# Kernel optimization log

Hardware: AMD Instinct MI355X
Metric: run time of the kernel (lower is better)

Reference implementation:

```python
"""Hybrid bidirectional encoder layer (DEPTH layers) applied to two request groups with shared weights.

Per layer (sandwich RMSNorm + adaLN shift/scale/gate from the conditioning vector c around every sub-layer):
  1. half-step SwiGLU FFN (residual weight 1/2)
  2. parallel token mixing on one normalised input: ONE combined input projection whose columns are split into
     [MLA q-latent | MLA kv-latent | MLA shared rotary key | RG-LRU x-branch | RG-LRU gelu-gate branch |
      attention merge gate | LRU merge gate]; branch A = multi-head latent attention (bidirectional),
     branch B = centred short conv + bidirectional RG-LRU; each branch projected to D_MODEL, merged by
     per-channel sigmoid gates, then ONE output projection
  3. half-step SwiGLU FFN (residual weight 1/2)
Inputs : x_prompt (BATCH, SEQ, D_MODEL), x_sample (DEC_BATCH, DEC_SEQ, D_MODEL),
         c_prompt (BATCH, D_MODEL), c_sample (DEC_BATCH, D_MODEL), weights stacked over DEPTH.
Outputs: (y_prompt (BATCH, SEQ, D_MODEL), y_sample (DEC_BATCH, DEC_SEQ, D_MODEL)).
"""
import jax, jax.numpy as jnp
from jax import lax

D_MODEL = 1024
BATCH = 16
SEQ = 2048
DEPTH = 1
DEC_BATCH = 16
DEC_SEQ = 4096

N_HEADS = 8
QK_NOPE_DIM = 64
QK_ROPE_DIM = 32
QK_DIM = QK_NOPE_DIM + QK_ROPE_DIM
V_HEAD_DIM = 64
Q_LORA_RANK = 256
KV_LORA_RANK = 128
ATTN_WIDTH = N_HEADS * V_HEAD_DIM
ROPE_THETA = 10000.0
Q_BLOCK = 128
LRU_WIDTH = D_MODEL
LRU_BLOCKS = 8
LRU_BLOCK_DIM = LRU_WIDTH // LRU_BLOCKS
CONV_WIDTH = 4
LRU_C = 8.0
N_DIRECTIONS = 2
D_FF = 2816
FFN_RESIDUAL = 0.5
N_SUBLAYERS = 3
EPS = 1e-6
SPLIT_POINTS = (
    Q_LORA_RANK,
    Q_LORA_RANK + KV_LORA_RANK,
    Q_LORA_RANK + KV_LORA_RANK + QK_ROPE_DIM,
    Q_LORA_RANK + KV_LORA_RANK + QK_ROPE_DIM + LRU_WIDTH,
    Q_LORA_RANK + KV_LORA_RANK + QK_ROPE_DIM + 2 * LRU_WIDTH,
    Q_LORA_RANK + KV_LORA_RANK + QK_ROPE_DIM + 2 * LRU_WIDTH + D_MODEL,
)
COMBINED_WIDTH = Q_LORA_RANK + KV_LORA_RANK + QK_ROPE_DIM + 2 * LRU_WIDTH + 2 * D_MODEL


def rmsnorm(x, g):
    xf = x.astype(jnp.float32)
    y = xf * lax.rsqrt(jnp.mean(xf * xf, axis=-1, keepdims=True) + EPS)
    return (y * g.astype(jnp.float32)).astype(x.dtype)


def rope_tables(seq_len):
    inv = 1.0 / (ROPE_THETA ** (jnp.arange(0, QK_ROPE_DIM, 2, dtype=jnp.float32) / QK_ROPE_DIM))
    ang = jnp.arange(seq_len, dtype=jnp.float32)[:, None] * inv[None, :]
    return jnp.cos(ang), jnp.sin(ang)


def apply_rope(x, cos, sin):
    x1, x2 = jnp.split(x.astype(jnp.float32), 2, axis=-1)
    c = cos[None, :, None, :]
    s = sin[None, :, None, :]
    return jnp.concatenate([x1 * c - x2 * s, x2 * c + x1 * s], axis=-1).astype(x.dtype)


def swiglu(h, w_gu, w_down):
    g, u = jnp.split(h @ w_gu, 2, axis=-1)
    return (jax.nn.silu(g) * u) @ w_down


def bidir_attention(q, k, v):
    b, s = q.shape[0], q.shape[1]
    nb = s // Q_BLOCK
    qb = q.reshape(b, nb, Q_BLOCK, N_HEADS, QK_DIM).transpose(1, 0, 2, 3, 4)
    scale = QK_DIM ** -0.5

    def one_block(qblk):
        sc = jnp.einsum("bqhd,bkhd->bhqk", qblk, k, preferred_element_type=jnp.float32) * scale
        p = jax.nn.softmax(sc, axis=-1)
        return jnp.einsum("bhqk,bkhd->bqhd", p.astype(v.dtype), v)

    o = lax.map(one_block, qb)
    return o.transpose(1, 0, 2, 3, 4).reshape(b, s, ATTN_WIDTH)


def mla_branch(c_q, c_kv, k_rope, cos, sin, g_q_norm, g_kv_norm, w_q_b, w_kv_b, w_attn_o):
    b, s = c_q.shape[0], c_q.shape[1]
    q = (rmsnorm(c_q, g_q_norm) @ w_q_b).reshape(b, s, N_HEADS, QK_DIM)
    q = jnp.concatenate([q[..., :QK_NOPE_DIM], apply_rope(q[..., QK_NOPE_DIM:], cos, sin)], axis=-1)
    kv = (rmsnorm(c_kv, g_kv_norm) @ w_kv_b).reshape(b, s, N_HEADS, QK_NOPE_DIM + V_HEAD_DIM)
    k_nope, v = kv[..., :QK_NOPE_DIM], kv[..., QK_NOPE_DIM:]
    k_r = apply_rope(k_rope[:, :, None, :], cos, sin)
    k = jnp.concatenate([k_nope, jnp.broadcast_to(k_r, (b, s, N_HEADS, QK_ROPE_DIM))], axis=-1)
    return bidir_attention(q, k, v) @ w_attn_o


def centred_depthwise_conv(x, w, bias):
    s = x.shape[1]
    left = (CONV_WIDTH - 1) // 2
    right = CONV_WIDTH - 1 - left
    xp = jnp.pad(x, ((0, 0), (left, right), (0, 0)))
    out = bias + xp[:, 0:s, :] * w[0]
    for j in range(1, CONV_WIDTH):
        out = out + xp[:, j:j + s, :] * w[j]
    return out


def block_diag_linear(x, w, bias):
    b, s = x.shape[0], x.shape[1]
    xb = x.reshape(b, s, LRU_BLOCKS, LRU_BLOCK_DIM)
    return jnp.einsum("bsnd,nde->bsne", xb, w).reshape(b, s, LRU_WIDTH) + bias


def rglru_direction(x, w_a, b_a, w_i, b_i, lam, reverse):
    r = jax.nn.sigmoid(block_diag_linear(x, w_a, b_a).astype(jnp.float32))
    i = jax.nn.sigmoid(block_diag_linear(x, w_i, b_i).astype(jnp.float32))
    log_a = -LRU_C * r * jax.nn.softplus(-lam.astype(jnp.float32))
    a = jnp.exp(log_a)
    u = jnp.sqrt(-jnp.expm1(2.0 * log_a)) * (i * x.astype(jnp.float32))

    def combine(e1, e2):
        a1, b1 = e1
        a2, b2 = e2
        return a1 * a2, a2 * b1 + b2

    _, h = lax.associative_scan(combine, (a, u), axis=1, reverse=reverse)
    return h


def encoder_layer(x, c, cos, sin, w_ada, b_ada, g_pre, g_post, w_ffn1_gu, w_ffn1_down, w_in,
                  g_q_norm, g_kv_norm, w_q_b, w_kv_b, w_attn_o, conv_w, conv_b,
                  lru_w_a, lru_b_a, lru_w_i, lru_b_i, lru_lambda, w_lru_o, w_out,
                  w_ffn2_gu, w_ffn2_down):
    b = x.shape[0]
    mod = (jax.nn.silu(c) @ w_ada + b_ada).reshape(b, N_SUBLAYERS, 3, D_MODEL)
    shift = mod[:, :, 0, None, :]
    scl = mod[:, :, 1, None, :]
    gate = mod[:, :, 2, None, :]

    h = rmsnorm(x, g_pre[0]) * (1.0 + scl[:, 0]) + shift[:, 0]
    f = rmsnorm(swiglu(h, w_ffn1_gu, w_ffn1_down), g_post[0])
    x = x + FFN_RESIDUAL * gate[:, 0] * f

    h = rmsnorm(x, g_pre[1]) * (1.0 + scl[:, 1]) + shift[:, 1]
    z = h @ w_in
    c_q, c_kv, k_rope, x_lru, y_lru, g_att, g_lru = jnp.split(z, SPLIT_POINTS, axis=-1)
    o_att = mla_branch(c_q, c_kv, k_rope, cos, sin, g_q_norm, g_kv_norm, w_q_b, w_kv_b, w_attn_o)
    xc = centred_depthwise_conv(x_lru, conv_w, conv_b)
    h_lru = (rglru_direction(xc, lru_w_a[0], lru_b_a[0], lru_w_i[0], lru_b_i[0], lru_lambda[0], False)
             + rglru_direction(xc, lru_w_a[1], lru_b_a[1], lru_w_i[1], lru_b_i[1], lru_lambda[1], True))
    o_lru = (h_lru.astype(x.dtype) * jax.nn.gelu(y_lru)) @ w_lru_o
    merged = jax.nn.sigmoid(g_att) * o_att + jax.nn.sigmoid(g_lru) * o_lru
    m = rmsnorm(merged @ w_out, g_post[1])
    x = x + gate[:, 1] * m

    h = rmsnorm(x, g_pre[2]) * (1.0 + scl[:, 2]) + shift[:, 2]
    f = rmsnorm(swiglu(h, w_ffn2_gu, w_ffn2_down), g_post[2])
    return x + FFN_RESIDUAL * gate[:, 2] * f


def setup_inputs(seed: int = 0) -> dict:
    key = jax.random.key(seed)
    ks = jax.random.split(key, 32)
    f32 = jnp.float32

    def normal(k, shape, scale):
        return jax.random.normal(k, shape, f32) * scale

    u = jax.random.uniform(ks[24], (DEPTH, N_DIRECTIONS, LRU_WIDTH), f32, minval=0.9, maxval=0.999)
    a_base = u ** (1.0 / LRU_C)
    lru_lambda = jnp.log(a_base) - jnp.log1p(-a_base)
    return {
        "x_prompt": normal(ks[0], (BATCH, SEQ, D_MODEL), 1.0),
        "x_sample": normal(ks[1], (DEC_BATCH, DEC_SEQ, D_MODEL), 1.0),
        "c_prompt": normal(ks[2], (BATCH, D_MODEL), 1.0),
        "c_sample": normal(ks[3], (DEC_BATCH, D_MODEL), 1.0),
        "w_ada": normal(ks[4], (DEPTH, D_MODEL, N_SUBLAYERS * 3 * D_MODEL), 0.5 * D_MODEL ** -0.5),
        "b_ada": normal(ks[5], (DEPTH, N_SUBLAYERS * 3 * D_MODEL), 0.02),
        "g_pre": 1.0 + normal(ks[6], (DEPTH, N_SUBLAYERS, D_MODEL), 0.05),
        "g_post": 1.0 + normal(ks[7], (DEPTH, N_SUBLAYERS, D_MODEL), 0.05),
        "w_ffn1_gu": normal(ks[8], (DEPTH, D_MODEL, 2 * D_FF), D_MODEL ** -0.5),
        "w_ffn1_down": normal(ks[9], (DEPTH, D_FF, D_MODEL), D_FF ** -0.5),
        "w_in": normal(ks[10], (DEPTH, D_MODEL, COMBINED_WIDTH), D_MODEL ** -0.5),
        "g_q_norm": 1.0 + normal(ks[11], (DEPTH, Q_LORA_RANK), 0.05),
        "g_kv_norm": 1.0 + normal(ks[12], (DEPTH, KV_LORA_RANK), 0.05),
        "w_q_b": normal(ks[13], (DEPTH, Q_LORA_RANK, N_HEADS * QK_DIM), Q_LORA_RANK ** -0.5),
        "w_kv_b": normal(ks[14], (DEPTH, KV_LORA_RANK, N_HEADS * (QK_NOPE_DIM + V_HEAD_DIM)), KV_LORA_RANK ** -0.5),
        "w_attn_o": normal(ks[15], (DEPTH, ATTN_WIDTH, D_MODEL), ATTN_WIDTH ** -0.5),
        "conv_w": normal(ks[16], (DEPTH, CONV_WIDTH, LRU_WIDTH), CONV_WIDTH ** -0.5),
        "conv_b": normal(ks[17], (DEPTH, LRU_WIDTH), 0.02),
        "lru_w_a": normal(ks[18], (DEPTH, N_DIRECTIONS, LRU_BLOCKS, LRU_BLOCK_DIM, LRU_BLOCK_DIM), LRU_BLOCK_DIM ** -0.5),
        "lru_b_a": normal(ks[19], (DEPTH, N_DIRECTIONS, LRU_WIDTH), 0.1),
        "lru_w_i": normal(ks[20], (DEPTH, N_DIRECTIONS, LRU_BLOCKS, LRU_BLOCK_DIM, LRU_BLOCK_DIM), LRU_BLOCK_DIM ** -0.5),
        "lru_b_i": normal(ks[21], (DEPTH, N_DIRECTIONS, LRU_WIDTH), 0.1),
        "lru_lambda": lru_lambda,
        "w_lru_o": normal(ks[22], (DEPTH, LRU_WIDTH, D_MODEL), LRU_WIDTH ** -0.5),
        "w_out": normal(ks[23], (DEPTH, D_MODEL, D_MODEL), D_MODEL ** -0.5),
        "w_ffn2_gu": normal(ks[25], (DEPTH, D_MODEL, 2 * D_FF), D_MODEL ** -0.5),
        "w_ffn2_down": normal(ks[26], (DEPTH, D_FF, D_MODEL), D_FF ** -0.5),
    }


def reference(x_prompt, x_sample, c_prompt, c_sample, w_ada, b_ada, g_pre, g_post, w_ffn1_gu,
              w_ffn1_down, w_in, g_q_norm, g_kv_norm, w_q_b, w_kv_b, w_attn_o, conv_w, conv_b,
              lru_w_a, lru_b_a, lru_w_i, lru_b_i, lru_lambda, w_lru_o, w_out, w_ffn2_gu, w_ffn2_down):
    cos_p, sin_p = rope_tables(x_prompt.shape[1])
    cos_s, sin_s = rope_tables(x_sample.shape[1])
    y_prompt = x_prompt
    y_sample = x_sample
    for l in range(DEPTH):
        layer_params = (w_ada[l], b_ada[l], g_pre[l], g_post[l], w_ffn1_gu[l], w_ffn1_down[l], w_in[l],
                        g_q_norm[l], g_kv_norm[l], w_q_b[l], w_kv_b[l], w_attn_o[l], conv_w[l], conv_b[l],
                        lru_w_a[l], lru_b_a[l], lru_w_i[l], lru_b_i[l], lru_lambda[l], w_lru_o[l], w_out[l],
                        w_ffn2_gu[l], w_ffn2_down[l])
        y_prompt = encoder_layer(y_prompt, c_prompt, cos_p, sin_p, *layer_params)
        y_sample = encoder_layer(y_sample, c_sample, cos_s, sin_s, *layer_params)
    return (y_prompt, y_sample)
```

## Files before the change

kernel.hip:

```cpp
#include <hip/hip_runtime.h>
#include <hip/hip_cooperative_groups.h>
#include <cstdio>
#include <cstdint>
namespace cg = cooperative_groups;
#ifndef MK_SP2_ALL
#define MK_SP2_ALL false
#endif

#define LAS __attribute__((address_space(3)))
typedef unsigned short bf16_t;
typedef short bf16x8 __attribute__((ext_vector_type(8)));
typedef short v4i16_t __attribute__((ext_vector_type(4)));
typedef float f32x4 __attribute__((ext_vector_type(4)));
typedef float f32x2 __attribute__((ext_vector_type(2)));
typedef unsigned u32x4 __attribute__((ext_vector_type(4)));
typedef unsigned u32x2 __attribute__((ext_vector_type(2)));

constexpr int D = 1024, DFF = 2816, TP = 32768, TS = 65536, T = TP + TS, SP = 2048, SS = 4096;
constexpr int NQ = 768, NKV = 512;
constexpr float EPS = 1e-6f;
constexpr int NTHREADS = 512, NWAVES = 8;

constexpr size_t KiB = 1024, MiB = 1024 * 1024;
constexpr size_t WS_WGU1 = 0, WS_WDN1 = 11 * MiB, WS_WINA = 16 * MiB + 512 * KiB, WS_WINB = 21 * MiB + 512 * KiB, WS_WQKV = 25 * MiB + 512 * KiB,
                 WS_WAO = 27 * MiB, WS_WLO = 28 * MiB, WS_WOUT = 30 * MiB, WS_WGU2 = 32 * MiB, WS_WDN2 = 43 * MiB, WS_WG = 48 * MiB + 512 * KiB,
                 WS_MOD = 49 * MiB + 512 * KiB, WS_ROPE = 50 * MiB + 768 * KiB, WS_STATS = 51 * MiB + 256 * KiB, WS_KR = 52 * MiB;
constexpr size_t WS_H = 64 * MiB, WS_F = 256 * MiB, WS_BIG = 448 * MiB;
constexpr size_t WS_ZQ = WS_BIG, WS_XL = WS_BIG + 96 * MiB, WS_GY = WS_BIG + 288 * MiB, WS_ACT = WS_BIG, WS_END = 976 * MiB;
constexpr int LDS_BYTES = 139264;

struct Params { const float* in[27]; float* out; unsigned char* ws; int ph_lo, ph_hi; };

typedef __bf16 bf16x2_t __attribute__((ext_vector_type(2)));
__device__ __forceinline__ unsigned pk_bf16(float lo, float hi) { const f32x2 v = {lo, hi}; const bf16x2_t b = __builtin_convertvector(v, bf16x2_t); return __builtin_bit_cast(unsigned, b); }
__device__ __forceinline__ float lo_bf(unsigned w) { return __uint_as_float(w << 16); }
__device__ __forceinline__ float hi_bf(unsigned w) { return __uint_as_float(w & 0xffff0000u); }
__device__ __forceinline__ float bf2f(bf16_t h) { return __uint_as_float((unsigned)h << 16); }
__device__ __forceinline__ float fexp(float x) { return __builtin_amdgcn_exp2f(x * 1.4426950408889634f); }
__device__ __forceinline__ float fsigmoid(float x) { return __builtin_amdgcn_rcpf(1.0f + fexp(-x)); }
__device__ __forceinline__ float fsilu(float x) { return x * fsigmoid(x); }
__device__ __forceinline__ float fgelu(float x) { return x * fsigmoid(1.5957691216057308f * (x + 0.044715f * x * x * x)); }
__device__ __forceinline__ float wave_sum(float v) {
#pragma unroll
    for (int o = 1; o < 64; o <<= 1) v += __shfl_xor(v, o);
    return v;
}
__device__ __forceinline__ int row_batch(int row) { return row < TP ? (row >> 11) : 16 + ((row - TP) >> 12); }
__device__ __forceinline__ int row_pos(int row) { return row < TP ? (row & (SP - 1)) : ((row - TP) & (SS - 1)); }

namespace pg8 {
constexpr int BM = 256, BK = 64, HALF = 128, HTB = HALF * BK * 2, STAGE_BYTES = 8 * HTB, NXCD = 8, WGM = 8;
__host__ __device__ __forceinline__ int lds_byte(int r, int c) { const int st = (r >> 4) * 2 + (c >> 5), rr = r & 15, cc = c & 31, ob = rr * 64 + cc * 2; return st * 1024 + (ob ^ (((ob >> 9) & 1) << 5)); }
__host__ __device__ __forceinline__ void stage_rc(int b, int& R, int& C) { const int st = b / 1024, sb = b % 1024, swz = sb ^ (((sb >> 9) & 1) << 5); R = (st >> 1) * 16 + swz / 64; C = (st & 1) * 32 + (swz % 64) / 2; }
__host__ __device__ __forceinline__ int perm32(int rho) { const int n = rho >> 4, i = rho & 15; return 8 * (i >> 2) + 4 * n + (i & 3); }

struct Unit { int pm, pn; };
struct Gemm { const bf16_t* A; const bf16_t* Bt; int lda, K; };

struct StaticOrder {
    int nM, nN, nwg, G, c;
    __device__ void init(int M, int N, int G_, int c_) { nM = M / BM; nN = N / BM; nwg = nM * nN; G = G_; c = c_; }
    __device__ bool next(int i, Unit& u) const {
        const long L = (long)i * G + c; if (L >= nwg) return false;
        int wgid = (int)L; { const int q = nwg / NXCD, r = nwg % NXCD, xcd = wgid % NXCD, off = wgid / NXCD; wgid = (xcd < r ? xcd * (q + 1) : r * (q + 1) + (xcd - r) * q) + off; }
        const int nig = WGM * nN, gid = wgid / nig, fm = gid * WGM, gsz = (nM - fm) < WGM ? (nM - fm) : WGM;
        u.pm = fm + ((wgid % nig) % gsz); u.pn = (wgid % nig) / gsz; return true;
    }
};

template <class Epi, bool SP2 = false>
__device__ __forceinline__ void gemm_phase(LAS unsigned char* lds, const Gemm g, const StaticOrder& S, const Epi& E) {
    const int tid = threadIdx.x, wid = __builtin_amdgcn_readfirstlane(tid >> 6), lane = tid & 63, wr = wid >> 2, wc = wid & 3, fr = lane & 15, fq = lane >> 4;
    const int K = g.K, nt = K / BK, lda = g.lda;
    unsigned voffA[2], voffB[2];
#pragma unroll
    for (int i = 0; i < 2; ++i) { int R, C; stage_rc(tid * 16 + i * 8192, R, C); const int Rb = Epi::PERM ? ((R & ~31) + perm32(R & 31)) : R;
        voffA[i] = (unsigned)(R * lda + C) * 2u; voffB[i] = (unsigned)(Rb * K + C) * 2u; }
    const size_t kstep = (size_t)(BK * 2);
    const size_t hstepA = (size_t)HALF * lda * 2, hstepB = (size_t)HALF * K * 2;
    const size_t tstepA = 2 * hstepA, tstepB = 2 * hstepB;
    const unsigned ldsw = (unsigned)wid * 1024u;
    const int aoff = lds_byte(wr * 64 + fr, fq * 8), boff = lds_byte(wc * 32 + fr, fq * 8);
#define PG8_SA(b, h) (((b) * 2 + (h)) * HTB)
#define PG8_SB(b, h) ((4 + (b) * 2 + (h)) * HTB)
#define PG8_STAGE(bufoff, gbase, voff) do { _Pragma("unroll") for (int _i = 0; _i < 2; ++_i) \
        __builtin_amdgcn_global_load_lds((const unsigned*)((const char*)(gbase) + (voff)[_i]), (LAS unsigned*)(lds + (bufoff) + ldsw + _i * 8192), 16, 0, 0); } while (0)
#define PG8_LDA(dst, b, h) do { _Pragma("unroll") for (int m = 0; m < 4; ++m) _Pragma("unroll") for (int k = 0; k < 2; ++k) dst[m][k] = *(const LAS bf16x8*)(lds + PG8_SA(b, h) + aoff + m * 2048 + k * 1024); } while (0)
#define PG8_LDB(dst, b, h) do { _Pragma("unroll") for (int n = 0; n < 2; ++n) _Pragma("unroll") for (int k = 0; k < 2; ++k) dst[n][k] = *(const LAS bf16x8*)(lds + PG8_SB(b, h) + boff + n * 2048 + k * 1024); } while (0)
#define PG8_MMA(ai, bj, At, Bt) do { __builtin_amdgcn_s_setprio(1); _Pragma("unroll") for (int m = 0; m < 4; ++m) _Pragma("unroll") for (int n = 0; n < 2; ++n) _Pragma("unroll") for (int k = 0; k < 2; ++k) \
        acc[ai][bj][m][n] = __builtin_amdgcn_mfma_f32_16x16x32_bf16(Bt[n][k], At[m][k], acc[ai][bj][m][n], 0, 0, 0); __builtin_amdgcn_s_setprio(0); } while (0)
#define PG8_WAIT_V(n) asm volatile("s_waitcnt vmcnt(" #n ")" ::: "memory")
#define PG8_WAIT_L(n) asm volatile("s_waitcnt lgkmcnt(" #n ")" ::: "memory")
#define PG8_BAR __builtin_amdgcn_s_barrier()
#define PG8_SCHED __builtin_amdgcn_sched_barrier(0)
    Unit cur, nxt; int ui = 0;
    if (!S.next(0, cur)) return;
    f32x4 acc[2][2][4][2];
#pragma unroll
    for (int a = 0; a < 2; ++a)
#pragma unroll
        for (int b = 0; b < 2; ++b)
#pragma unroll
            for (int m = 0; m < 4; ++m)
#pragma unroll
                for (int n = 0; n < 2; ++n) acc[a][b][m][n] = (f32x4){0.f, 0.f, 0.f, 0.f};
    bf16x8 At[4][2], B0[2][2], B1[2][2];
    const char* cA = (const char*)g.A + (size_t)cur.pm * tstepA; const char* cB = (const char*)g.Bt + (size_t)cur.pn * tstepB;
    if constexpr (SP2) {
        PG8_STAGE(PG8_SB(0, 0), cB, voffB); PG8_STAGE(PG8_SB(0, 1), cB + hstepB, voffB); PG8_STAGE(PG8_SA(0, 0), cA, voffA); PG8_STAGE(PG8_SA(0, 1), cA + hstepA, voffA);
        if (wr == 1) PG8_BAR;
        PG8_WAIT_V(2); PG8_BAR;
        PG8_STAGE(PG8_SB(1, 0), cB + kstep, voffB); PG8_STAGE(PG8_SA(1, 0), cA + kstep, voffA); PG8_STAGE(PG8_SB(1, 1), cB + hstepB + kstep, voffB);
        PG8_WAIT_V(6); PG8_BAR;
    } else {
    PG8_STAGE(PG8_SB(0, 0), cB, voffB); PG8_STAGE(PG8_SA(0, 0), cA, voffA); PG8_STAGE(PG8_SB(0, 1), cB + hstepB, voffB); PG8_STAGE(PG8_SA(0, 1), cA + hstepA, voffA);
    if (wr == 1) PG8_BAR;
    PG8_WAIT_V(4); PG8_BAR;
    PG8_STAGE(PG8_SB(1, 0), cB + kstep, voffB); PG8_STAGE(PG8_SA(1, 0), cA + kstep, voffA); PG8_STAGE(PG8_SB(1, 1), cB + hstepB + kstep, voffB);
    PG8_WAIT_V(6); PG8_BAR;
    }
    for (;;) {
        const bool has_next = S.next(ui + 1, nxt);
        const char* nA = has_next ? (const char*)g.A + (size_t)nxt.pm * tstepA : cA; const char* nB = has_next ? (const char*)g.Bt + (size_t)nxt.pn * tstepB : cB;
        for (int t = 0; t < nt; t += 2) {
            const bool last = (t == nt - 2);
            const char* a1 = cA + (size_t)(t + 1) * kstep;
            const char* a2 = last ? nA : cA + (size_t)(t + 2) * kstep; const char* b2 = last ? nB : cB + (size_t)(t + 2) * kstep;
            const char* a3 = a2 + kstep; const char* b3 = b2 + kstep;
            if constexpr (SP2) {
            PG8_LDB(B0, 0, 0); PG8_LDB(B1, 0, 1); PG8_SCHED; PG8_LDA(At, 0, 0); PG8_STAGE(PG8_SA(1, 1), a1 + hstepA, voffA);
            PG8_WAIT_V(8); PG8_WAIT_L(0); PG8_BAR; PG8_MMA(0, 0, At, B0); PG8_MMA(0, 1, At, B1); PG8_BAR; PG8_SCHED;
            PG8_LDA(At, 0, 1); PG8_STAGE(PG8_SB(0, 0), b2, voffB); PG8_STAGE(PG8_SB(0, 1), b2 + hstepB, voffB); PG8_STAGE(PG8_SA(0, 0), a2, voffA);
            PG8_WAIT_V(8); PG8_WAIT_L(0); PG8_BAR; PG8_MMA(1, 0, At, B0); PG8_MMA(1, 1, At, B1); PG8_BAR; PG8_SCHED;
            PG8_LDB(B0, 1, 0); PG8_LDB(B1, 1, 1); PG8_SCHED; PG8_LDA(At, 1, 0); PG8_STAGE(PG8_SA(0, 1), a2 + hstepA, voffA);
            PG8_WAIT_V(8); PG8_WAIT_L(0); PG8_BAR; PG8_MMA(0, 0, At, B0); PG8_MMA(0, 1, At, B1); PG8_BAR; PG8_SCHED;
            PG8_LDA(At, 1, 1); PG8_STAGE(PG8_SB(1, 0), b3, voffB); PG8_STAGE(PG8_SB(1, 1), b3 + hstepB, voffB); PG8_STAGE(PG8_SA(1, 0), a3, voffA);
            PG8_WAIT_V(8); PG8_WAIT_L(0); PG8_BAR; PG8_MMA(1, 0, At, B0); PG8_MMA(1, 1, At, B1); PG8_BAR; PG8_SCHED;
            } else {
            PG8_LDB(B0, 0, 0); PG8_SCHED; PG8_LDA(At, 0, 0); PG8_STAGE(PG8_SA(1, 1), a1 + hstepA, voffA);
            PG8_WAIT_L(8); PG8_BAR; PG8_WAIT_L(0); PG8_MMA(0, 0, At, B0); PG8_BAR; PG8_SCHED;
            PG8_LDB(B1, 0, 1); PG8_STAGE(PG8_SB(0, 0), b2, voffB);
            PG8_BAR; PG8_WAIT_L(0); PG8_MMA(0, 1, At, B1); PG8_BAR;
            PG8_LDA(At, 0, 1); PG8_STAGE(PG8_SA(0, 0), a2, voffA);
            PG8_BAR; PG8_WAIT_L(0); PG8_MMA(1, 0, At, B0); PG8_BAR; PG8_SCHED;
            PG8_STAGE(PG8_SB(0, 1), b2 + hstepB, voffB);
            PG8_WAIT_V(6); PG8_BAR; PG8_MMA(1, 1, At, B1); PG8_BAR;
            PG8_LDB(B0, 1, 0); PG8_SCHED; PG8_LDA(At, 1, 0); PG8_STAGE(PG8_SA(0, 1), a2 + hstepA, voffA);
            PG8_WAIT_L(8); PG8_BAR; PG8_WAIT_L(0); PG8_MMA(0, 0, At, B0); PG8_BAR; PG8_SCHED;
            PG8_LDB(B1, 1, 1); PG8_STAGE(PG8_SB(1, 0), b3, voffB);
            PG8_BAR; PG8_WAIT_L(0); PG8_MMA(0, 1, At, B1); PG8_BAR;
            PG8_LDA(At, 1, 1); PG8_STAGE(PG8_SA(1, 0), a3, voffA);
            PG8_BAR; PG8_WAIT_L(0); PG8_MMA(1, 0, At, B0); PG8_BAR; PG8_SCHED;
            PG8_STAGE(PG8_SB(1, 1), b3 + hstepB, voffB);
            PG8_WAIT_V(6); PG8_BAR; PG8_MMA(1, 1, At, B1); PG8_BAR;
            }
        }
        if constexpr (SP2) { if (wr == 0) PG8_BAR; }
        { int el; asm volatile("v_mbcnt_lo_u32_b32 %0, -1, 0\n\tv_mbcnt_hi_u32_b32 %0, -1, %0" : "=v"(el)); E(acc, cur, wr, wc, el & 15, el >> 4); }
        if (!has_next) break;
#pragma unroll
        for (int a = 0; a < 2; ++a)
#pragma unroll
            for (int b = 0; b < 2; ++b)
#pragma unroll
                for (int m = 0; m < 4; ++m)
#pragma unroll
                    for (int n = 0; n < 2; ++n) acc[a][b][m][n] = (f32x4){0.f, 0.f, 0.f, 0.f};
        cur = nxt; cA = nA; cB = nB; ++ui;
        if constexpr (SP2) { if (wr == 1) PG8_BAR; }
    }
    PG8_WAIT_V(0);
    if constexpr (!SP2) { if (wr == 0) PG8_BAR; }
    PG8_BAR;
#undef PG8_SA
#undef PG8_SB
#undef PG8_STAGE
#undef PG8_LDA
#undef PG8_LDB
#undef PG8_MMA
// ... 443 lines not shown
#pragma unroll
                        for (int j = 0; j < 4; ++j) { const float h = hl[j] + pl[j] * cin;
                            HF[(size_t)(row0 + t0 + 16 * mt + 4 * g + j) * D + ch] = (bf16_t)(pk_bf16(h, 0.f) & 0xffffu); }
                    }
                } else {
#pragma unroll
                    for (int mt = 3; mt >= 0; --mt) {
                        float P = 1.f, Hh = 0.f, pl[4], hl[4];
#pragma unroll
                        for (int j = 3; j >= 0; --j) { Hh = aa[mt][j] * Hh + ai[mt][j]; P *= aa[mt][j]; hl[j] = Hh; pl[j] = P; }
                        float A = P, Hs = Hh;
                        { const float A1 = __shfl_down(A, 16), H1 = __shfl_down(Hs, 16); if (g <= 2) { Hs = A * H1 + Hs; A = A * A1; } }
                        { const float A2 = __shfl_down(A, 32), H2 = __shfl_down(Hs, 32); if (g <= 1) { Hs = A * H2 + Hs; A = A * A2; } }
                        float Aex = __shfl_down(A, 16), Hex = __shfl_down(Hs, 16); if (g == 3) { Aex = 1.f; Hex = 0.f; }
                        const float cin = Aex * carry + Hex;
                        const float At = __shfl(A, lc), Ht = __shfl(Hs, lc);
                        carry = At * carry + Ht;
#pragma unroll
                        for (int j = 0; j < 4; ++j) { const float h = hl[j] + pl[j] * cin;
                            const size_t off = (size_t)(row0 + t0 + 16 * mt + 4 * g + j) * D + ch;
                            const float o = (hfv[mt][j] + h) * gyv[mt][j];
                            GY[off] = (bf16_t)(pk_bf16(o, 0.f) & 0xffffu); }
                    }
                }
            }
        }
        __syncthreads();
    }
}

constexpr int AK_PITCH = 208, AV_PITCH = 160, AK_BYTES = 64 * AK_PITCH, AV_BYTES = 64 * AV_PITCH, ABUF = AK_BYTES + AV_BYTES;
__device__ __forceinline__ void phase_attn(const Params& p, LAS unsigned char* lds) {
    const int tid = threadIdx.x, lane = tid & 63, wave = __builtin_amdgcn_readfirstlane(tid >> 6), g = lane >> 4, lc = lane & 15;
    const bf16_t* Q = (const bf16_t*)(p.ws + WS_F); const bf16_t* KN = (const bf16_t*)(p.ws + WS_XL); const bf16_t* V = KN + (size_t)T * NKV;
    const bf16_t* KR = (const bf16_t*)(p.ws + WS_KR); bf16_t* O = (bf16_t*)(p.ws + WS_ZQ);
    const float csc = 0.10206207261596577f * 1.4426950408889634f;
    const int srow = tid >> 3, sch = tid & 7;
    const int rrow = (tid & 255) >> 2, rch = tid & 3;
    const int vtr = (4 * g + (lc >> 2)) * AV_PITCH + (4 * (lc & 3)) * 2;
    for (int unit = blockIdx.x; unit < 3072; unit += gridDim.x) {
        int gb, h, qt, S, row0;
        if (unit < 2048) { gb = 16 + (unit >> 7); h = (unit & 127) >> 4; qt = unit & 15; S = SS; row0 = TP + (gb - 16) * SS; }
        else { const int u2 = unit - 2048; gb = u2 >> 6; h = (u2 & 63) >> 3; qt = u2 & 7; S = SP; row0 = gb * SP; }
        const int nkt = S >> 6;
        const int qrow = row0 + 256 * qt + 32 * wave;
        bf16x8 qf[2][3];
#pragma unroll
        for (int q2 = 0; q2 < 2; ++q2)
#pragma unroll
            for (int ks = 0; ks < 3; ++ks) qf[q2][ks] = *(const bf16x8*)(Q + (size_t)(qrow + 16 * q2 + lc) * NQ + 96 * h + 32 * ks + 8 * g);
#pragma unroll
        for (int q2 = 0; q2 < 2; ++q2) {
            const int pos = row_pos(qrow + 16 * q2 + lc), i0 = 8 * (g & 1);
            const float* rc = (const float*)(p.ws + WS_ROPE) + pos * 16 + i0; const float* rsn = rc + SS * 16;
            const f32x4 c0 = *(const f32x4*)rc, c1 = *(const f32x4*)(rc + 4), s0 = *(const f32x4*)rsn, s1 = *(const f32x4*)(rsn + 4);
            const float cc[8] = {c0.x, c0.y, c0.z, c0.w, c1.x, c1.y, c1.z, c1.w}, sn[8] = {s0.x, s0.y, s0.z, s0.w, s1.x, s1.y, s1.z, s1.w};
            const u32x4 mine = __builtin_bit_cast(u32x4, qf[q2][2]);
            u32x4 oth; oth.x = __shfl_xor(mine.x, 32); oth.y = __shfl_xor(mine.y, 32); oth.z = __shfl_xor(mine.z, 32); oth.w = __shfl_xor(mine.w, 32);
            const float xm[8] = {lo_bf(mine.x), hi_bf(mine.x), lo_bf(mine.y), hi_bf(mine.y), lo_bf(mine.z), hi_bf(mine.z), lo_bf(mine.w), hi_bf(mine.w)};
            const float xo[8] = {lo_bf(oth.x), hi_bf(oth.x), lo_bf(oth.y), hi_bf(oth.y), lo_bf(oth.z), hi_bf(oth.z), lo_bf(oth.w), hi_bf(oth.w)};
            float o[8];
#pragma unroll
            for (int e = 0; e < 8; ++e) o[e] = g < 2 ? (xm[e] * cc[e] - xo[e] * sn[e]) : (xm[e] * cc[e] + xo[e] * sn[e]);
            u32x4 w; w.x = pk_bf16(o[0], o[1]); w.y = pk_bf16(o[2], o[3]); w.z = pk_bf16(o[4], o[5]); w.w = pk_bf16(o[6], o[7]);
            qf[q2][2] = __builtin_bit_cast(bf16x8, w);
        }
        f32x4 oacc[4][2];
#pragma unroll
        for (int dt = 0; dt < 4; ++dt) { oacc[dt][0] = (f32x4){0.f, 0.f, 0.f, 0.f}; oacc[dt][1] = (f32x4){0.f, 0.f, 0.f, 0.f}; }
        float mrun[2] = {-1e30f, -1e30f}, lrun[2] = {0.f, 0.f};
        u32x4 gk, gr, gv;
        gk = *(const u32x4*)(KN + (size_t)(row0 + srow) * NKV + 64 * h + 8 * sch);
        gv = *(const u32x4*)(V + (size_t)(row0 + srow) * NKV + 64 * h + 8 * sch);
        gr = *(const u32x4*)(KR + (size_t)(row0 + rrow) * 32 + 8 * rch);
        __syncthreads();
        *(LAS u32x4*)(lds + srow * AK_PITCH + sch * 16) = gk;
        *(LAS u32x4*)(lds + AK_BYTES + srow * AV_PITCH + sch * 16) = gv;
        if (tid < 256) *(LAS u32x4*)(lds + rrow * AK_PITCH + 128 + rch * 16) = gr;
        __syncthreads();
        for (int kt = 0; kt < nkt; ++kt) {
            LAS unsigned char* kb = lds + (kt & 1) * ABUF; LAS unsigned char* vb = kb + AK_BYTES;
            LAS unsigned char* nb = lds + ((kt + 1) & 1) * ABUF;
            const bool more = kt + 1 < nkt;
            if (more) { const int kr0 = row0 + 64 * (kt + 1);
                gk = *(const u32x4*)(KN + (size_t)(kr0 + srow) * NKV + 64 * h + 8 * sch);
                gv = *(const u32x4*)(V + (size_t)(kr0 + srow) * NKV + 64 * h + 8 * sch);
                gr = *(const u32x4*)(KR + (size_t)(kr0 + rrow) * 32 + 8 * rch); }
            f32x4 sacc[4][2];
#pragma unroll
            for (int k4 = 0; k4 < 4; ++k4) { sacc[k4][0] = (f32x4){0.f, 0.f, 0.f, 0.f}; sacc[k4][1] = (f32x4){0.f, 0.f, 0.f, 0.f}; }
#pragma unroll
            for (int ks = 0; ks < 3; ++ks)
#pragma unroll
                for (int k4 = 0; k4 < 4; ++k4) { const bf16x8 kf = *(const LAS bf16x8*)(kb + (16 * k4 + lc) * AK_PITCH + (32 * ks + 8 * g) * 2);
                    sacc[k4][0] = __builtin_amdgcn_mfma_f32_16x16x32_bf16(kf, qf[0][ks], sacc[k4][0], 0, 0, 0);
                    sacc[k4][1] = __builtin_amdgcn_mfma_f32_16x16x32_bf16(kf, qf[1][ks], sacc[k4][1], 0, 0, 0); }
            bf16x8 pf[2][2];
#pragma unroll
            for (int q2 = 0; q2 < 2; ++q2) {
                float mx = sacc[0][q2][0];
#pragma unroll
                for (int k4 = 0; k4 < 4; ++k4)
#pragma unroll
                    for (int j = 0; j < 4; ++j) mx = fmaxf(mx, sacc[k4][q2][j]);
                mx = fmaxf(mx, __shfl_xor(mx, 16)); mx = fmaxf(mx, __shfl_xor(mx, 32));
                const float mnew = fmaxf(mrun[q2], mx * csc);
                const float alpha = __builtin_amdgcn_exp2f(mrun[q2] - mnew);
                mrun[q2] = mnew;
                float ps = 0.f; float pv[4][4];
#pragma unroll
                for (int k4 = 0; k4 < 4; ++k4)
#pragma unroll
                    for (int j = 0; j < 4; ++j) { const float e = __builtin_amdgcn_exp2f(sacc[k4][q2][j] * csc - mnew); pv[k4][j] = e; ps += e; }
                lrun[q2] = lrun[q2] * alpha + ps;
#pragma unroll
                for (int dt = 0; dt < 4; ++dt) oacc[dt][q2] *= alpha;
#pragma unroll
                for (int kk = 0; kk < 2; ++kk) {
                    u32x4 w; w.x = pk_bf16(pv[2 * kk][0], pv[2 * kk][1]); w.y = pk_bf16(pv[2 * kk][2], pv[2 * kk][3]);
                    w.z = pk_bf16(pv[2 * kk + 1][0], pv[2 * kk + 1][1]); w.w = pk_bf16(pv[2 * kk + 1][2], pv[2 * kk + 1][3]);
                    pf[q2][kk] = __builtin_bit_cast(bf16x8, w);
                }
            }
#pragma unroll
            for (int kk = 0; kk < 2; ++kk)
#pragma unroll
                for (int dt = 0; dt < 4; ++dt) {
                    const v4i16_t lo = __builtin_amdgcn_ds_read_tr16_b64_v4i16((LAS v4i16_t*)(vb + vtr + (32 * kk) * AV_PITCH + 32 * dt));
                    const v4i16_t hi = __builtin_amdgcn_ds_read_tr16_b64_v4i16((LAS v4i16_t*)(vb + vtr + (32 * kk + 16) * AV_PITCH + 32 * dt));
                    const bf16x8 vf = {lo[0], lo[1], lo[2], lo[3], hi[0], hi[1], hi[2], hi[3]};
                    oacc[dt][0] = __builtin_amdgcn_mfma_f32_16x16x32_bf16(vf, pf[0][kk], oacc[dt][0], 0, 0, 0);
                    oacc[dt][1] = __builtin_amdgcn_mfma_f32_16x16x32_bf16(vf, pf[1][kk], oacc[dt][1], 0, 0, 0);
                }
            if (more) {
                *(LAS u32x4*)(nb + srow * AK_PITCH + sch * 16) = gk;
                *(LAS u32x4*)(nb + AK_BYTES + srow * AV_PITCH + sch * 16) = gv;
                if (tid < 256) *(LAS u32x4*)(nb + rrow * AK_PITCH + 128 + rch * 16) = gr;
            }
            __syncthreads();
        }
#pragma unroll
        for (int q2 = 0; q2 < 2; ++q2) {
            float l = lrun[q2]; l += __shfl_xor(l, 16); l += __shfl_xor(l, 32);
            const float inv = 1.0f / l;
#pragma unroll
            for (int dt = 0; dt < 4; ++dt) { const f32x4 o = oacc[dt][q2] * inv;
                u32x2 w; w.x = pk_bf16(o[0], o[1]); w.y = pk_bf16(o[2], o[3]);
                *(u32x2*)(O + (size_t)(qrow + 16 * q2 + lc) * 512 + 64 * h + 16 * dt + 4 * g) = w; }
        }
    }
    __syncthreads();
}

constexpr int NPHASES = 16;
__global__ void __launch_bounds__(NTHREADS, 2) mega_fwd(Params p) {
    extern __shared__ __attribute__((aligned(16))) unsigned char lds_raw[];
    LAS unsigned char* lds = (LAS unsigned char*)lds_raw;
    cg::grid_group grid = cg::this_grid();
    unsigned char* ws = p.ws;
    const int G = gridDim.x, bid = blockIdx.x;
    bf16_t* Hb = (bf16_t*)(ws + WS_H); bf16_t* Fb = (bf16_t*)(ws + WS_F); bf16_t* ACT = (bf16_t*)(ws + WS_ACT);
    bf16_t* ZQ = (bf16_t*)(ws + WS_ZQ); bf16_t* XL = (bf16_t*)(ws + WS_XL); bf16_t* GY = (bf16_t*)(ws + WS_GY);
#ifndef TESTPH
#define TESTPH -1
#endif
#define IN(k) ((TESTPH < 0 || (k) == TESTPH) && p.ph_lo <= (k) && (k) < p.ph_hi)
#define SEAM(k) do { if (IN(k) && IN((k) + 1)) { __builtin_amdgcn_fence(__ATOMIC_RELEASE, "agent"); asm volatile("s_waitcnt vmcnt(0) lgkmcnt(0)" ::: "memory"); \
        grid.sync(); __builtin_amdgcn_fence(__ATOMIC_ACQUIRE, "agent"); asm volatile("s_waitcnt vmcnt(0) lgkmcnt(0)" ::: "memory"); } } while (0)
    if (IN(0)) phase_prep(p, lds);
    SEAM(0);
    if (IN(1)) phase_rows<false, true>(p, 0, 0, 0.f, true);
    SEAM(1);
#define FFN_PHASES(ffn, pb) do { \
        if (IN(pb)) { \
            pg8::Gemm g{Hb, (const bf16_t*)(ws + ((ffn) ? WS_WGU2 : WS_WGU1)), D, D}; pg8::StaticOrder S; S.init(T, 2 * DFF, G, bid); \
            pg8::EpiSwiglu E{ACT, DFF}; \
            GEMM_PHASE(pg8::EpiSwiglu, lds, g, S, E); \
        } \
        SEAM(pb); \
        if (IN((pb) + 1)) { \
            pg8::Gemm g{ACT, (const bf16_t*)(ws + ((ffn) ? WS_WDN2 : WS_WDN1)), DFF, DFF}; pg8::StaticOrder S; S.init(T, D, G, bid); \
            pg8::EpiAct<0> E{Fb, D, 0}; \
            GEMM_PHASE(pg8::EpiAct<0>, lds, g, S, E); \
        } \
        SEAM((pb) + 1); } while (0)
    FFN_PHASES(0, 2);
        if (IN(4)) phase_rows<true, true>(p, 0, 1, 0.5f, true);
        SEAM(4);
        if (IN(5)) {
            pg8::Gemm g{Hb, (const bf16_t*)(ws + WS_WINA), D, D}; pg8::StaticOrder S; S.init(T, 2560, G, bid);
            pg8::EpiWinA E{ZQ, XL, GY};
            GEMM_PHASE(pg8::EpiWinA, lds, g, S, E);
        }
        SEAM(5);
        if (IN(6)) { phase_stats(p); phase_lru(p, lds); }
        SEAM(6);
        if (IN(7)) {
            pg8::Gemm g{ZQ, (const bf16_t*)(ws + WS_WQKV), 512, 384}; pg8::StaticOrder S; S.init(T, 1792, G, bid);
            pg8::EpiQKV E{Fb, XL, (const float*)(ws + WS_STATS)};
            GEMM_PHASE2(pg8::EpiQKV, lds, g, S, E);
        }
        SEAM(7);
        if (IN(8)) phase_attn(p, lds);
        SEAM(8);
        if (IN(9)) {
            pg8::Gemm g{Hb, (const bf16_t*)(ws + WS_WINB), D, D}; pg8::StaticOrder S; S.init(T, 2048, G, bid);
            pg8::EpiWinB E{Fb, XL};
            GEMM_PHASE(pg8::EpiWinB, lds, g, S, E);
        }
        SEAM(9);
        if (IN(10)) {
            { pg8::Gemm g{ZQ, (const bf16_t*)(ws + WS_WAO), 512, 512}; pg8::StaticOrder S; S.init(T, D, G, bid);
              pg8::EpiGate<false> E{Fb, nullptr, Fb};
              GEMM_PHASE(pg8::EpiGate<false>, lds, g, S, E); }
            { pg8::Gemm g{GY, (const bf16_t*)(ws + WS_WLO), D, D}; pg8::StaticOrder S; S.init(T, D, G, bid);
              pg8::EpiGate<true> E{XL, Fb, XL};
              GEMM_PHASE(pg8::EpiGate<true>, lds, g, S, E); }
        }
        SEAM(10);
        if (IN(11)) {
            pg8::Gemm g{XL, (const bf16_t*)(ws + WS_WOUT), D, D}; pg8::StaticOrder S; S.init(T, D, G, bid);
            pg8::EpiAct<0> E{Fb, D, 0};
            GEMM_PHASE(pg8::EpiAct<0>, lds, g, S, E);
        }
        SEAM(11);
        if (IN(12)) phase_rows<true, true>(p, 1, 2, 1.0f, false);
        SEAM(12);
    FFN_PHASES(1, 13);
    if (IN(15)) phase_rows<true, false>(p, 2, 0, 0.5f, false);
#undef IN
#undef SEAM
}

extern "C" void kernel_launch(void* const* d_in, const int* in_sizes, int n_in, void* d_out, int out_size, void* d_ws, size_t ws_size, hipStream_t stream) {
    static int grid = 0;
    if (grid == 0) {
        if (n_in != 27 || out_size != T * D || ws_size < WS_END) { fprintf(stderr, "kernel_launch: unexpected shapes: n_in %d out %d ws %zu (need >= %zu)\n", n_in, out_size, ws_size, (size_t)WS_END); grid = -1; return; }
        int dev = 0, cus = 0, per_cu = 0;
        (void)hipGetDevice(&dev);
        (void)hipDeviceGetAttribute(&cus, hipDeviceAttributeMultiprocessorCount, dev);
        if (hipFuncSetAttribute((const void*)mega_fwd, hipFuncAttributeMaxDynamicSharedMemorySize, LDS_BYTES) != hipSuccess) { fprintf(stderr, "kernel_launch: hipFuncSetAttribute failed\n"); grid = -1; return; }
        if (hipOccupancyMaxActiveBlocksPerMultiprocessor(&per_cu, (const void*)mega_fwd, NTHREADS, LDS_BYTES) != hipSuccess || per_cu < 1) { fprintf(stderr, "kernel_launch: occupancy query failed (%d)\n", per_cu); per_cu = 1; }
        (void)hipGetLastError();
        grid = cus;
        fprintf(stderr, "kernel_launch: grid %d (per_cu %d)\n", grid, per_cu);
    }
    if (grid < 0) return;
    Params p{};
    for (int i = 0; i < 27; ++i) p.in[i] = (const float*)d_in[i];
    p.out = (float*)d_out; p.ws = (unsigned char*)d_ws;
#if defined(MK_SPLIT)
    for (int ph = 0; ph < NPHASES; ++ph) { p.ph_lo = ph; p.ph_hi = ph + 1;
        hipLaunchKernelGGL(mega_fwd, dim3(grid), dim3(NTHREADS), LDS_BYTES, stream, p); }
#else
    p.ph_lo = 0; p.ph_hi = NPHASES;
    void* args[] = {&p};
    hipError_t e = hipLaunchCooperativeKernel((const void*)mega_fwd, dim3(grid), dim3(NTHREADS), args, LDS_BYTES, stream);
    if (e != hipSuccess) fprintf(stderr, "kernel_launch: cooperative launch failed: %s (grid %d)\n", hipGetErrorString(e), grid);
#endif
}
```

Baseline: 8.794 ms.

## Replace cooperative grid.sync seams with hierarchical per-XCD atomic barrier

Swaps the cooperative-groups grid.sync between phases for a custom two-level barrier. Blocks first arrive on a per-XCD counter, and one leader per XCD then arrives on a global top counter, which is meant to cut cross-die atomic traffic and barrier latency. The barrier state is zeroed in phase 0 and finalised after the first grid.sync. It relies on relaxed atomics plus explicit fences, and falls back to a spin-count timeout. This adds correctness risk if phases are split across launches (ph_lo > 0), because the XCD counts are only set up at SEAM0.

```diff
diff --git a/kernel.hip b/kernel.hip
--- a/kernel.hip
+++ b/kernel.hip
@@ -25,6 +25,7 @@
 constexpr size_t WS_WGU1 = 0, WS_WDN1 = 11 * MiB, WS_WINA = 16 * MiB + 512 * KiB, WS_WINB = 21 * MiB + 512 * KiB, WS_WQKV = 25 * MiB + 512 * KiB,
                  WS_WAO = 27 * MiB, WS_WLO = 28 * MiB, WS_WOUT = 30 * MiB, WS_WGU2 = 32 * MiB, WS_WDN2 = 43 * MiB, WS_WG = 48 * MiB + 512 * KiB,
                  WS_MOD = 49 * MiB + 512 * KiB, WS_ROPE = 50 * MiB + 768 * KiB, WS_STATS = 51 * MiB + 256 * KiB, WS_KR = 52 * MiB;
+constexpr size_t WS_XBAR = 50 * MiB + 640 * KiB;
 constexpr size_t WS_H = 64 * MiB, WS_F = 256 * MiB, WS_BIG = 448 * MiB;
 constexpr size_t WS_ZQ = WS_BIG, WS_XL = WS_BIG + 96 * MiB, WS_GY = WS_BIG + 288 * MiB, WS_ACT = WS_BIG, WS_END = 976 * MiB;
 constexpr int LDS_BYTES = 139264;
@@ -774,6 +775,75 @@
     __syncthreads();
 }
 
+#define XB_TMO      128
+#define XB_XCNT(j)  (256  + 64 * (j))
+#define XB_XSUB(j)  (1280 + 64 * (j))
+#define XB_XGEN(j)  (2304 + 64 * (j))
+#define XB_TOP      3328
+#define XB_TOPGEN   3392
+#define XCD_BAR_WORDS 3456
+#define XB_SPIN_CAP (1u << 18)
+
+__device__ __forceinline__ unsigned xb_ld(unsigned* p)              { return __hip_atomic_load(p, __ATOMIC_RELAXED, __HIP_MEMORY_SCOPE_AGENT); }
+__device__ __forceinline__ unsigned xb_add(unsigned* p, unsigned v) { return __hip_atomic_fetch_add(p, v, __ATOMIC_RELAXED, __HIP_MEMORY_SCOPE_AGENT); }
+__device__ __forceinline__ unsigned xb_xcc_id() { return (unsigned)__builtin_amdgcn_s_getreg((3 << 11) | 20) & 0xFu; }
+#define XB_SPIN(cond, bar) do { unsigned _sp = 0; while (cond) { __builtin_amdgcn_s_sleep(1); \
+    if ((++_sp & 255u) == 0u) { if (xb_ld(&(bar)[XB_TMO])) break; if (_sp > XB_SPIN_CAP) { atomicAdd(&(bar)[XB_TMO], 1u); break; } } } } while (0)
+
+struct XcdBarrier {
+    unsigned* bar; unsigned x;
+    volatile LAS unsigned* st;
+};
+
+__device__ __forceinline__ XcdBarrier xcd_barrier_post(unsigned* bar, volatile LAS unsigned* st) {
+    XcdBarrier b; b.bar = bar; b.x = xb_xcc_id(); b.st = st;
+    if (threadIdx.x == 0) (void)xb_add(&bar[XB_XCNT(b.x)], 1u);
+    return b;
+}
+__device__ __forceinline__ void xcd_barrier_complete(unsigned* bar, unsigned x, unsigned& nloc, unsigned& nx) {
+    const unsigned G = gridDim.x * gridDim.y * gridDim.z;
+    unsigned sum, cnt, mine, sp = 0u;
+    for (;;) {
+        sum = 0u; cnt = 0u; mine = 0u;
+#pragma unroll
+        for (unsigned j = 0; j < 16; ++j) { const unsigned c = xb_ld(&bar[XB_XCNT(j)]); sum += c; cnt += (c > 0u) ? 1u : 0u; mine = (j == x) ? c : mine; }
+        if (sum == G) break;
+        __builtin_amdgcn_s_sleep(1);
+        if ((++sp & 255u) == 0u) { if (xb_ld(&bar[XB_TMO])) break; if (sp > XB_SPIN_CAP) { atomicAdd(&bar[XB_TMO], 1u); break; } }
+    }
+    nloc = mine > 0u ? mine : 1u; nx = cnt > 0u ? cnt : 1u;
+}
+
+__device__ __forceinline__ void xcd_barrier(const XcdBarrier& b) {
+    asm volatile("s_waitcnt vmcnt(0)" ::: "memory");
+    __syncthreads();
+    if (threadIdx.x == 0) {
+        unsigned* bar = b.bar;
+        __builtin_amdgcn_s_waitcnt(0);
+        unsigned nloc = b.st[0], nx = b.st[1];
+        if (nloc == 0u) { xcd_barrier_complete(bar, b.x, nloc, nx); b.st[0] = nloc; b.st[1] = nx; }
+        const unsigned old = xb_add(&bar[XB_XSUB(b.x)], 1u);
+        const unsigned gen = old / nloc;
+        if (old + 1u == (gen + 1u) * nloc) {
+            __builtin_amdgcn_fence(__ATOMIC_RELEASE, "agent");
+            asm volatile("s_waitcnt vmcnt(0)" ::: "memory");
+            const unsigned og = xb_add(&bar[XB_TOP], 1u);
+            const unsigned tg = og / nx;
+            if (og + 1u == (tg + 1u) * nx) xb_add(&bar[XB_TOPGEN], 1u);
+            else XB_SPIN(xb_ld(&bar[XB_TOPGEN]) == tg, bar);
+            __builtin_amdgcn_fence(__ATOMIC_ACQUIRE, "agent");
+            xb_add(&bar[XB_XGEN(b.x)], 1u);
+            asm volatile("s_waitcnt vmcnt(0)" ::: "memory");
+        } else {
+            XB_SPIN(xb_ld(&bar[XB_XGEN(b.x)]) == gen, bar);
+            __builtin_amdgcn_fence(__ATOMIC_ACQUIRE, "agent");
+            asm volatile("s_waitcnt vmcnt(0)" ::: "memory");
+        }
+    }
+    __syncthreads();
+}
+
+
 constexpr int NPHASES = 16;
 __global__ void __launch_bounds__(NTHREADS, 2) mega_fwd(Params p) {
     extern __shared__ __attribute__((aligned(16))) unsigned char lds_raw[];
@@ -787,10 +857,17 @@
 #define TESTPH -1
 #endif
 #define IN(k) ((TESTPH < 0 || (k) == TESTPH) && p.ph_lo <= (k) && (k) < p.ph_hi)
-#define SEAM(k) do { if (IN(k) && IN((k) + 1)) { __builtin_amdgcn_fence(__ATOMIC_RELEASE, "agent"); asm volatile("s_waitcnt vmcnt(0) lgkmcnt(0)" ::: "memory"); \
-        grid.sync(); __builtin_amdgcn_fence(__ATOMIC_ACQUIRE, "agent"); asm volatile("s_waitcnt vmcnt(0) lgkmcnt(0)" ::: "memory"); } } while (0)
-    if (IN(0)) phase_prep(p, lds);
-    SEAM(0);
+#define SEAM0() do { if (IN(0) && IN(1)) { __builtin_amdgcn_fence(__ATOMIC_RELEASE, "agent"); asm volatile("s_waitcnt vmcnt(0) lgkmcnt(0)" ::: "memory"); \
+        grid.sync(); __builtin_amdgcn_fence(__ATOMIC_ACQUIRE, "agent"); asm volatile("s_waitcnt vmcnt(0) lgkmcnt(0)" ::: "memory"); \
+        xb = xcd_barrier_post((unsigned*)(p.ws + WS_XBAR), xbst); } } while (0)
+#define SEAM(k) do { if (IN(k) && IN((k) + 1)) xcd_barrier(xb); } while (0)
+    volatile LAS unsigned* xbst = (volatile LAS unsigned*)(lds + LDS_BYTES - 16);
+    if (threadIdx.x < 4) xbst[threadIdx.x] = 0u;
+    __syncthreads();
+    XcdBarrier xb; xb.bar = (unsigned*)(p.ws + WS_XBAR); xb.x = 0; xb.st = xbst;
+    if (IN(0)) { if (bid == 0) { unsigned* xw = (unsigned*)(p.ws + WS_XBAR); for (int i = threadIdx.x; i < XCD_BAR_WORDS; i += NTHREADS) xw[i] = 0u; }
+        phase_prep(p, lds); }
+    SEAM0();
     if (IN(1)) phase_rows<false, true>(p, 0, 0, 0.f, true);
     SEAM(1);
 #define FFN_PHASES(ffn, pb) do { \
```

After: 7.873 ms. -10.5%, faster.
